# Performance work log

Measured on AMD Instinct MI355X. Metric: run time of the kernel, lower is better.

## Reference

```python
import math
import jax, jax.numpy as jnp
from jax import lax
import numpy as np

D_MODEL = 1024
BATCH = 2
SEQ = 8192
DEPTH = 2

HEAD_DIM = 64
N_RET = 6
N_NSA = 6
N_KV = 2
HPG = N_NSA // N_KV
N_GM = 4
GM_DIM = 64
RET_W = N_RET * HEAD_DIM
NSA_W = N_NSA * HEAD_DIM
GM_W = N_GM * GM_DIM
MIX_W = RET_W + NSA_W + GM_W
RET_CHUNK = 128
CMP_LEN = 32
CMP_STRIDE = 16
SEL_BLOCK = 64
N_SEL = 16
WINDOW = 512
Q_BLOCK = 128
GM_CHUNK = 128
N_BUCKETS = 32
MAX_DISTANCE = 128
ROPE_THETA = 10000.0
D_FF = -(-8 * D_MODEL // (3 * 256)) * 256
SPLIT_SIZES = (RET_W, RET_W, RET_W, RET_W, NSA_W, 3 * 2 * N_KV * HEAD_DIM, 3 * N_NSA, 2 * GM_W)
IN_W = sum(SPLIT_SIZES)
EPS = 1e-6
BIG = 1e9
NEG = -1e30


def rms_norm(x, gain=None):
    xf = x.astype(jnp.float32)
    y = xf * lax.rsqrt(jnp.mean(xf * xf, axis=-1, keepdims=True) + EPS)
    if gain is not None:
        y = y * gain.astype(jnp.float32)
    return y.astype(x.dtype)


def rope(x, pos):
    half = x.shape[-1] // 2
    inv = ROPE_THETA ** (-jnp.arange(half, dtype=jnp.float32) / half)
    ang = pos.astype(jnp.float32)[:, None] * inv[None, :]
    cos = jnp.cos(ang)[None, :, None, :]
    sin = jnp.sin(ang)[None, :, None, :]
    x1 = x[..., :half].astype(jnp.float32)
    x2 = x[..., half:].astype(jnp.float32)
    return jnp.concatenate([x1 * cos - x2 * sin, x2 * cos + x1 * sin], axis=-1).astype(x.dtype)


def t5_bucket(dist):
    n = jnp.maximum(dist, 0)
    max_exact = N_BUCKETS // 2
    nf = jnp.maximum(n, 1).astype(jnp.float32)
    large = max_exact + (jnp.log(nf / max_exact) / math.log(MAX_DISTANCE / max_exact)
                         * (N_BUCKETS - max_exact)).astype(jnp.int32)
    large = jnp.minimum(large, N_BUCKETS - 1)
    return jnp.where(n < max_exact, n, large)


def masked_softmax(logits, mask):
    s = jnp.where(mask, logits.astype(jnp.float32), NEG)
    return jax.nn.softmax(s, axis=-1) * mask


def retention(q, k, v, g):
    B, T, H, d = q.shape
    C = RET_CHUNK
    nc = T // C
    f32 = jnp.float32
    to_chunks = lambda a: a.astype(f32).reshape(B, nc, C, H, d).transpose(0, 3, 1, 2, 4)
    qc, kc, vc = to_chunks(q), to_chunks(k * d ** -0.5), to_chunks(v)
    log_gamma = jnp.log(1.0 - 2.0 ** (-5.0 - jnp.arange(H, dtype=f32)))
    idx = jnp.arange(C, dtype=f32)
    diff = idx[:, None] - idx[None, :]
    decay = jnp.where(diff >= 0, jnp.exp(jnp.maximum(diff, 0.0)[None] * log_gamma[:, None, None]), 0.0)
    scores = jnp.einsum('bhcnd,bhcmd->bhcnm', qc, kc) * decay[:, None]
    inner = jnp.einsum('bhcnm,bhcme->bhcne', scores, vc)
    zeta = jnp.exp((C - 1 - idx)[None, :] * log_gamma[:, None])
    xi = jnp.exp((idx + 1)[None, :] * log_gamma[:, None])
    chunk_decay = jnp.exp(C * log_gamma)

    def step(R, kv):
        kt, vt = kv
        R_new = chunk_decay[None, :, None, None] * R + jnp.einsum('bhmd,bhme->bhde', kt * zeta[None, :, :, None], vt)
        return R_new, R

    R0 = jnp.zeros((B, H, d, d), f32)
    _, R_prev = lax.scan(step, R0, (kc.transpose(2, 0, 1, 3, 4), vc.transpose(2, 0, 1, 3, 4)))
    cross = jnp.einsum('bhcnd,cbhde->bhcne', qc, R_prev) * xi[None, :, None, :, None]
    o = (inner + cross).transpose(0, 2, 3, 1, 4).reshape(B, T, H, d)
    o = rms_norm(o) * jax.nn.silu(g.astype(f32))
    return o.reshape(B, T, H * d).astype(q.dtype)


def nsa(q, kv, gates, q_gain, k_gain, cmp_pe, cmp_w1, cmp_w2, rel_bias):
    B, T, _, d = q.shape
    out_dtype = q.dtype
    q = rms_norm(q, q_gain) * d ** -0.5
    q = q.reshape(B, T, N_KV, HPG, d).transpose(0, 2, 3, 1, 4)
    kv = kv.transpose(2, 3, 0, 4, 1, 5)

    n_cmp = (T - CMP_LEN) // CMP_STRIDE + 1
    blk_idx = np.arange(n_cmp)[:, None] * CMP_STRIDE + np.arange(CMP_LEN)[None, :]

    def compress(a, j):
        blocks = a[:, :, blk_idx] + cmp_pe[j]
        flat = blocks.reshape(B, N_KV, n_cmp, CMP_LEN * d)
        return jax.nn.gelu(flat @ cmp_w1[j]) @ cmp_w2[j]

    k_cmp = rms_norm(compress(kv[0, 0], 0), k_gain[0])
    v_cmp = compress(kv[0, 1], 1)
    cmp_end = jnp.asarray(blk_idx[:, -1], jnp.int32)

    n_slc = T // SEL_BLOCK
    n_sel = min(N_SEL, n_slc)
    k_sel = rms_norm(kv[1, 0], k_gain[1]).reshape(B, N_KV, n_slc, SEL_BLOCK, d)
    v_sel = kv[1, 1].reshape(B, N_KV, n_slc, SEL_BLOCK, d)
    cs = np.arange(n_cmp)[:, None] * CMP_STRIDE
    ss = np.arange(n_slc)[None, :] * SEL_BLOCK
    overlap = np.clip(np.minimum(cs + CMP_LEN, ss + SEL_BLOCK) - np.maximum(cs, ss), 0, None) // CMP_STRIDE
    overlap = jnp.asarray(overlap, jnp.float32)

    pad = ((0, 0), (0, 0), (WINDOW, 0), (0, 0))
    k_win = jnp.pad(rms_norm(kv[2, 0], k_gain[2]), pad)
    v_win = jnp.pad(kv[2, 1], pad)

    gates_t = jax.nn.sigmoid(gates.astype(jnp.float32)).reshape(B, T, N_KV, HPG, 3).transpose(0, 2, 3, 1, 4)
    bias_tab = rel_bias.reshape(N_BUCKETS, N_KV, HPG)
    bi = jnp.arange(B)[:, None, None, None]
    gi = jnp.arange(N_KV)[None, :, None, None]
    K_SEL = n_sel * SEL_BLOCK

    def block(i):
        q0 = i * Q_BLOCK
        qb = lax.dynamic_slice_in_dim(q, q0, Q_BLOCK, axis=3)
        t = q0 + jnp.arange(Q_BLOCK, dtype=jnp.int32)

        dist_c = t[:, None] - cmp_end[None, :]
        bias_c = bias_tab[t5_bucket(dist_c)].transpose(2, 3, 0, 1)
        s_c = jnp.einsum('bghqd,bgnd->bghqn', qb, k_cmp) + bias_c
        p_c = masked_softmax(s_c, dist_c >= 0)
        o_c = jnp.einsum('bghqn,bgnd->bghqd', p_c, v_cmp)

        imp = jnp.einsum('bghqn,nj->bgqj', p_c, overlap)
        cur = (t // SEL_BLOCK)[:, None]
        j = jnp.arange(n_slc)[None, :]
        imp = jnp.where((j == 0) | (j == cur) | (j == cur - 1), BIG, imp)
        imp = jnp.where(j > cur, -BIG, imp)
        _, sel = lax.top_k(imp, n_sel)
        ks = k_sel[bi, gi, sel].reshape(B, N_KV, Q_BLOCK, K_SEL, d)
        vs = v_sel[bi, gi, sel].reshape(B, N_KV, Q_BLOCK, K_SEL, d)
        pos = sel[..., None] * SEL_BLOCK + jnp.arange(SEL_BLOCK, dtype=jnp.int32)
        dist_s = (t[None, None, :, None, None] - pos).reshape(B, N_KV, Q_BLOCK, K_SEL)
        bias_s = bias_tab[t5_bucket(dist_s), gi].transpose(0, 1, 4, 2, 3)
        s_s = jnp.einsum('bghqd,bgqkd->bghqk', qb, ks) + bias_s
        p_s = masked_softmax(s_s, (dist_s >= 0)[:, :, None])
        o_s = jnp.einsum('bghqk,bgqkd->bghqd', p_s, vs)

        kw = lax.dynamic_slice_in_dim(k_win, q0, WINDOW + Q_BLOCK, axis=2)
        vw = lax.dynamic_slice_in_dim(v_win, q0, WINDOW + Q_BLOCK, axis=2)
        s_pos = q0 - WINDOW + jnp.arange(WINDOW + Q_BLOCK, dtype=jnp.int32)
        dist_w = t[:, None] - s_pos[None, :]
        mask_w = (dist_w >= 0) & (dist_w < WINDOW) & (s_pos[None, :] >= 0)
        bias_w = bias_tab[t5_bucket(dist_w)].transpose(2, 3, 0, 1)
        s_w = jnp.einsum('bghqd,bgkd->bghqk', qb, kw) + bias_w
        p_w = masked_softmax(s_w, mask_w)
        o_w = jnp.einsum('bghqk,bgkd->bghqd', p_w, vw)

        g = lax.dynamic_slice_in_dim(gates_t, q0, Q_BLOCK, axis=3)
        return g[..., 0:1] * o_c + g[..., 1:2] * o_s + g[..., 2:3] * o_w

    out = lax.map(block, jnp.arange(T // Q_BLOCK, dtype=jnp.int32))
    return out.transpose(1, 0, 4, 2, 3, 5).reshape(B, T, N_NSA * d).astype(out_dtype)


def spatial_gating(z, ws, b):
    B, T, _ = z.shape
    nch = T // GM_CHUNK
    z = jax.nn.gelu(z)
    u, v = jnp.split(z, 2, axis=-1)
    v = rms_norm(v.reshape(B, nch, GM_CHUNK, N_GM, GM_DIM))
    causal = jnp.tril(jnp.ones((GM_CHUNK, GM_CHUNK), ws.dtype))
    sv = jnp.einsum('gts,bcsgd->bctgd', ws * causal, v) + b.T[None, None, :, :, None]
    return (u.reshape(B, nch, GM_CHUNK, N_GM, GM_DIM) * sv).reshape(B, T, GM_W)


def setup_inputs(seed: int = 0) -> dict:
    key = jax.random.key(seed)
    ks = jax.random.split(key, 16)
    f32 = jnp.float32
    nrm = lambda k, shape, scale: jax.random.normal(k, shape, f32) * scale
    return {
        "x": nrm(ks[0], (BATCH, SEQ, D_MODEL), 1.0),
        "attn_norm": 1.0 + nrm(ks[1], (DEPTH, D_MODEL), 0.02),
        "w_in": nrm(ks[2], (DEPTH, D_MODEL, IN_W), D_MODEL ** -0.5),
        "w_out": nrm(ks[3], (DEPTH, MIX_W, D_MODEL), MIX_W ** -0.5),
        "nsa_q_gain": 1.0 + nrm(ks[4], (DEPTH, HEAD_DIM), 0.02),
        "nsa_k_gain": 1.0 + nrm(ks[5], (DEPTH, 3, HEAD_DIM), 0.02),
        "cmp_pe": nrm(ks[6], (DEPTH, 2, CMP_LEN, HEAD_DIM), 0.1),
        "cmp_w1": nrm(ks[7], (DEPTH, 2, CMP_LEN * HEAD_DIM, HEAD_DIM), (CMP_LEN * HEAD_DIM) ** -0.5),
        "cmp_w2": nrm(ks[8], (DEPTH, 2, HEAD_DIM, HEAD_DIM), HEAD_DIM ** -0.5),
        "gm_ws": nrm(ks[9], (DEPTH, N_GM, GM_CHUNK, GM_CHUNK), GM_CHUNK ** -0.5),
        "gm_b": 1.0 + nrm(ks[10], (DEPTH, N_GM, GM_CHUNK), 0.02),
        "ffn_norm": 1.0 + nrm(ks[11], (DEPTH, D_MODEL), 0.02),
        "w_gate_up": nrm(ks[12], (DEPTH, D_MODEL, 2 * D_FF), D_MODEL ** -0.5),
        "w_down": nrm(ks[13], (DEPTH, D_FF, D_MODEL), D_FF ** -0.5),
        "rel_bias": nrm(ks[14], (N_BUCKETS, N_NSA), 0.5),
    }


def reference(x, attn_norm, w_in, w_out, nsa_q_gain, nsa_k_gain, cmp_pe, cmp_w1, cmp_w2,
              gm_ws, gm_b, ffn_norm, w_gate_up, w_down, rel_bias):
    B, T, _ = x.shape
    pos = jnp.arange(T, dtype=jnp.int32)
    split_points = [int(s) for s in np.cumsum(SPLIT_SIZES)[:-1]]
    for l in range(DEPTH):
        h = rms_norm(x, attn_norm[l])
        proj = h @ w_in[l]
        r_q, r_k, r_v, r_g, n_q, n_kv, n_g, gm_z = jnp.split(proj, split_points, axis=-1)
        hs = (B, T, N_RET, HEAD_DIM)
        ret_o = retention(rope(r_q.reshape(hs), pos), rope(r_k.reshape(hs), pos),
                          r_v.reshape(hs), r_g.reshape(hs))
        nsa_o = nsa(n_q.reshape(B, T, N_NSA, HEAD_DIM),
                    n_kv.reshape(B, T, 3, 2, N_KV, HEAD_DIM),
                    n_g.reshape(B, T, N_NSA, 3),
                    nsa_q_gain[l], nsa_k_gain[l], cmp_pe[l], cmp_w1[l], cmp_w2[l], rel_bias)
        gm_o = spatial_gating(gm_z, gm_ws[l], gm_b[l])
        mix = jnp.concatenate([ret_o, nsa_o.astype(ret_o.dtype), gm_o.astype(ret_o.dtype)], axis=-1)
        x = x + (mix @ w_out[l]).astype(x.dtype)
        h = rms_norm(x, ffn_norm[l])
        gate, up = jnp.split(h @ w_gate_up[l], 2, axis=-1)
        x = x + ((jax.nn.silu(gate) * up) @ w_down[l]).astype(x.dtype)
    return x
```

## Files before the change

kernel.hip:

```cpp
#include <hip/hip_runtime.h>
#include <hip/hip_cooperative_groups.h>
#include <stdint.h>
#include <stdio.h>
namespace cg = cooperative_groups;
namespace pg8 {
#define PG8_LAS __attribute__((address_space(3)))
typedef unsigned short bf16_t;
typedef short bf16x8 __attribute__((ext_vector_type(8)));
typedef float f32x4 __attribute__((ext_vector_type(4)));
typedef unsigned u32x4 __attribute__((ext_vector_type(4)));
constexpr int BM = 256, BK = 64, HALF = 128, HTB = HALF * BK * 2  , STAGE_BYTES = 8 * HTB, NXCD = 8, WGM = 8;

__host__ __device__ __forceinline__ int lds_byte(int r, int c) { const int st = (r >> 4) * 2 + (c >> 5), rr = r & 15, cc = c & 31, ob = rr * 64 + cc * 2; return st * 1024 + (ob ^ (((ob >> 9) & 1) << 5)); }
__host__ __device__ __forceinline__ void stage_rc(int b, int& R, int& C) { const int st = b / 1024, sb = b % 1024, swz = sb ^ (((sb >> 9) & 1) << 5); R = (st >> 1) * 16 + swz / 64; C = (st & 1) * 32 + (swz % 64) / 2; }
__host__ __device__ __forceinline__ int perm32(int rho) { const int n = rho >> 4, i = rho & 15; return 8 * (i >> 2) + 4 * n + (i & 3); }

struct Unit { int pm, pn; };
struct Gemm { const bf16_t* A; const bf16_t* Bt; int M, N, K; };

struct StaticOrder {
    int nM, nN, nwg, G, c;
    __host__ __device__ void init(int M, int N, int G_, int c_) { nM = M / BM; nN = N / BM; nwg = nM * nN; G = G_; c = c_; }
    __host__ __device__ bool next(int i, Unit& u) const {
        const long L = (long)i * G + c; if (L >= nwg) return false;
// ... 565 lines not shown
  asm volatile("s_waitcnt lgkmcnt(0)\n\ts_barrier" ::: "memory");
#undef DMA_K
#undef DMA_V
#undef ROT
#undef EX
#undef SELBIT
#undef PKW
#undef PAF
#undef VFR
#undef VRD
#undef KRD
#undef ENDW
#undef GAPA
#undef GAPB
#undef STEP
}
#undef SBAR
#undef PIN
#undef MFMA
#undef WAIT_BAR
#undef MX3
}

__device__ __forceinline__ float ret_loggamma(int h) { return log1pf(-exp2f(-5.f - (float)h)); }
__device__ __forceinline__ void ret_kv_item(const Cx& cx, const P& p, int item, float* sm) {
  const int c = item & 63, bh = item >> 6, b = bh / 6, h = bh % 6, tid = cx.tid;
  const bf16_t* HB = (const bf16_t*)(p.ws + OFF_HB);
  const bf16_t* Kp = HB + ((size_t)(6 + h) * M_ + b * T_ + c * 128) * 64;
  const bf16_t* Vp = HB + ((size_t)(12 + h) * M_ + b * T_ + c * 128) * 64;
  float* Ks = sm; float* Vs = sm + 8192;
  const float lg = ret_loggamma(h);
  for (int i = tid; i < 8192; i += NTHR) { const int m = i >> 6; Ks[i] = bf2f(Kp[i]) * expf((float)(127 - m) * lg); Vs[i] = bf2f(Vp[i]); }
  __syncthreads();
  const int d = tid >> 3, e0 = (tid & 7) * 8;
  float acc[8];
#pragma unroll
  for (int j = 0; j < 8; ++j) acc[j] = 0.f;
  for (int m = 0; m < 128; ++m) { const float kd = Ks[m * 64 + d];
#pragma unroll
    for (int j = 0; j < 8; ++j) acc[j] += kd * Vs[m * 64 + e0 + j]; }
  float* S = (float*)(p.ws + OFF_RS) + (size_t)item * 4096 + d * 64 + e0;
#pragma unroll
  for (int j = 0; j < 8; ++j) S[j] = acc[j];
}
__device__ __forceinline__ void ph_scan(const Cx& cx, const P& p) {
  float* S = (float*)(p.ws + OFF_RS);
  for (int i = cx.bid * NTHR + cx.tid; i < 12 * 4096; i += cx.G * NTHR) {
    const int bh = i >> 12, de = i & 4095, h = bh % 6;
    const float cd = expf(128.f * ret_loggamma(h));
    float R = 0.f;
    for (int c = 0; c < 64; ++c) { float* q = S + ((size_t)(bh * 64 + c) * 4096 + de); const float kv = *q; *q = R; R = cd * R + kv; }
  }
}
__device__ __forceinline__ void ret_out_item(const Cx& cx, const P& p, int item, float* sm) {
  const int c = item & 63, bh = item >> 6, b = bh / 6, h = bh % 6, tid = cx.tid;
  const bf16_t* HB = (const bf16_t*)(p.ws + OFF_HB);
  const size_t r0 = (size_t)b * T_ + c * 128;
  const bf16_t* Qp = HB + ((size_t)(0 + h) * M_ + r0) * 64;
  const bf16_t* Kp = HB + ((size_t)(6 + h) * M_ + r0) * 64;
  const bf16_t* Vp = HB + ((size_t)(12 + h) * M_ + r0) * 64;
  const bf16_t* Gp = HB + ((size_t)(18 + h) * M_ + r0) * 64;
  const float* R = (const float*)(p.ws + OFF_RS) + (size_t)item * 4096;
  float* Qs = sm;
  float* red = sm + 128 * 65;
  bf16_t* Ks = (bf16_t*)(red + 512);
  bf16_t* Vs = Ks + 8192;
  const float lg = ret_loggamma(h);
  for (int i = tid; i < 8192; i += NTHR) { Ks[i] = Kp[i]; Vs[i] = Vp[i]; Qs[(i >> 6) * 65 + (i & 63)] = bf2f(Qp[i]); }
  __syncthreads();
  const int n = tid & 127, qt = tid >> 7;
  const float* qr = Qs + n * 65;
  float o[16];
#pragma unroll
  for (int j = 0; j < 16; ++j) o[j] = 0.f;
  for (int m = 0; m <= n; ++m) {
    float s = 0.f;
#pragma unroll 8
    for (int d = 0; d < 64; ++d) s += qr[d] * bf2f(Ks[m * 64 + d]);
    s *= expf((float)(n - m) * lg);
#pragma unroll
    for (int j = 0; j < 16; ++j) o[j] += s * bf2f(Vs[m * 64 + qt * 16 + j]);
  }
  const float xi = expf((float)(n + 1) * lg);
  for (int d = 0; d < 64; ++d) { const float qd = qr[d] * xi;
#pragma unroll
    for (int j = 0; j < 16; ++j) o[j] += qd * R[d * 64 + qt * 16 + j]; }
  float ss = 0.f;
#pragma unroll
  for (int j = 0; j < 16; ++j) ss += o[j] * o[j];
  red[tid] = ss;
  __syncthreads();
  const float rs = rsqrtf(((red[n] + red[n + 128]) + (red[n + 256] + red[n + 384])) * (1.f / 64.f) + EPS);
  bf16_t* mix = (bf16_t*)(p.ws + OFF_MIX) + (r0 + n) * D_ + h * 64 + qt * 16;
#pragma unroll
  for (int j = 0; j < 16; ++j) { const float g = bf2f(Gp[n * 64 + qt * 16 + j]); mix[j] = f2bf(o[j] * rs * (g * sigmoidf(g))); }
}
__device__ __forceinline__ void gmlp_item(const Cx& cx, const P& p, int layer, int item, float* sm) {
  const int g = item & 3, bc = item >> 2, tid = cx.tid;
  const size_t r0 = (size_t)bc * 128;
  const bf16_t* HB = (const bf16_t*)(p.ws + OFF_HB);
  const bf16_t* Up = HB + ((size_t)(42 + g) * M_ + r0) * 64;
  const bf16_t* Vp = HB + ((size_t)(46 + g) * M_ + r0) * 64;
  float* Vs = sm;
  for (int i = tid; i < 8192; i += NTHR) Vs[i] = bf2f(Vp[i]);
  __syncthreads();
  const int t = tid >> 2, qt = tid & 3;
  const float* wrow = p.gm_ws + ((size_t)(layer * 4 + g) * 128 + t) * 128;
  float acc[16];
#pragma unroll
  for (int j = 0; j < 16; ++j) acc[j] = 0.f;
  for (int s = 0; s <= t; ++s) { const float w = wrow[s];
#pragma unroll
    for (int j = 0; j < 16; ++j) acc[j] += w * Vs[s * 64 + qt * 16 + j]; }
  const float bias = p.gm_b[(layer * 4 + g) * 128 + t];
  bf16_t* mix = (bf16_t*)(p.ws + OFF_MIX) + (r0 + t) * D_ + 768 + g * 64 + qt * 16;
#pragma unroll
  for (int j = 0; j < 16; ++j) mix[j] = f2bf(bf2f(Up[t * 64 + qt * 16 + j]) * (acc[j] + bias));
}
__device__ __forceinline__ void cmp_item(const Cx& cx, const P& p, int layer, int item, float* sm) {
  const int o8 = item & 63, j = (item >> 6) & 1, bg = item >> 7, b = bg >> 1, g = bg & 1, tid = cx.tid;
  const int slot = 30 + j * 2 + g;
  const bf16_t* src = (const bf16_t*)(p.ws + OFF_HB) + ((size_t)slot * M_ + (size_t)b * T_) * 64;
  float* xs = sm; float* pes = sm + 144 * 64; float* hid = pes + 2048;
  const int tok0 = 128 * o8;
  for (int i = tid; i < 144 * 64; i += NTHR) { const int tok = tok0 + (i >> 6); xs[i] = (tok < T_) ? bf2f(src[(size_t)tok * 64 + (i & 63)]) : 0.f; }
  for (int i = tid; i < 2048; i += NTHR) pes[i] = p.cmp_pe[(size_t)(layer * 2 + j) * 2048 + i];
  __syncthreads();
  const int f = tid & 63, nq = tid >> 6;
  const float* w1 = p.cmp_w1 + (size_t)(layer * 2 + j) * 2048 * 64;
  float a0 = 0.f;
  for (int i = 0; i < 2048; ++i) { const int l = i >> 6, d = i & 63; a0 += (xs[(16 * nq + l) * 64 + d] + pes[i]) * w1[(size_t)i * 64 + f]; }
  hid[nq * 64 + f] = gelu_tanh(a0);
  __syncthreads();
  const float* w2 = p.cmp_w2 + (size_t)(layer * 2 + j) * 4096;
  float o0 = 0.f;
  for (int ff = 0; ff < 64; ++ff) o0 += hid[nq * 64 + ff] * w2[ff * 64 + f];
  if (j == 0) { const float s0 = wave_sum(o0 * o0); o0 = o0 * rsqrtf(s0 * (1.f / 64.f) + EPS) * p.k_gain[(layer * 3 + 0) * 64 + f]; }
  bf16_t* dst = (bf16_t*)(p.ws + (j == 0 ? OFF_KC : OFF_VC)) + (size_t)bg * 512 * 64;
  const int n0 = 8 * o8 + nq;
  dst[(size_t)n0 * 64 + f] = (n0 < 511) ? f2bf(o0) : (bf16_t)0;
}
#define L2E 1.4426950408889634f
__device__ __forceinline__ void topk_unit(const Cx& cx, const P& p, int u, char* lds) {
  using att::bf16x8; using att::f32x16;
  const int tid = cx.tid, lane = tid & 63, r32 = lane & 31, hi = lane >> 5, wid = cx.wv, grp = wid & 3, half = wid >> 2;
  const int qb = 63 - (u >> 2), bg = u & 3, b = bg >> 1, g = bg & 1, q0 = qb * 128;
  const int ntile64 = ((((q0 + 127) >> 4) + 1) + 63) >> 6;
  const bf16_t* KCb = (const bf16_t*)(p.ws + OFF_KC) + (size_t)bg * 512 * 64;
  const unsigned lds0 = (unsigned)(uintptr_t)lds;
  constexpr int L_IMP = 65536, L_LSUM = 131072 + 1024, L_TAB = 139264;
  for (int i = tid; i < ntile64 * 512; i += NTHR) { const int n = i >> 3, c = i & 7;
    *(u32x4*)(lds + (n >> 6) * 8192 + c * 1024 + (n & 63) * 16) = *(const u32x4*)(KCb + (size_t)n * 64 + c * 8); }
  float* tabw = (float*)(lds + L_TAB);
  for (int i = tid; i < 3 * 115; i += NTHR) { const int h = i / 115, k = i % 115; tabw[i] = ((const float*)(p.ws + OFF_BTAB))[(g * 3 + h) * 768 + k]; }
  float* impw = (float*)(lds + L_IMP) + wid * 2048;
#pragma unroll
  for (int s2 = 0; s2 < 32; ++s2) impw[s2 * 64 + lane] = 0.f;
  __syncthreads();
  const __attribute__((address_space(3))) float* tab = (const __attribute__((address_space(3))) float*)(uintptr_t)(lds0 + L_TAB);
  const att::lds_cptr kp0 = (att::lds_cptr)(uintptr_t)lds0 + hi * 1024 + r32 * 16;
  const int tq0 = q0 + grp * 32, t = tq0 + r32, cur = tq0 >> 6;
  const int NT32 = ((tq0 >> 4) + 1 + 31) >> 5;
  const int Th = (NT32 + 1) >> 1, T0 = half ? Th : 0, T1 = half ? NT32 : Th;
  const int nfar = (tq0 - 144) >> 4;
  const int Tnear0 = (nfar >= 31) ? ((nfar - 31) >> 5) + 1 : 0;
  const bf16_t* HB = (const bf16_t*)(p.ws + OFF_HB);
  float b31[3];
#pragma unroll
  for (int h = 0; h < 3; ++h) b31[h] = p.rel_bias[31 * 6 + g * 3 + h] * L2E;
  const int dl0 = t - 31 - 64 * hi;
  f32x16 zero16 = f32x16{}; asm volatile("" : "+v"(zero16));
#define TK_SCORES(T, h, sv) do { const att::lds_cptr kp_ = kp0 + ((T) >> 1) * 8192 + ((T) & 1) * 512; \
    const bf16x8 k0_ = *(const __attribute__((address_space(3))) bf16x8*)(kp_), k1_ = *(const __attribute__((address_space(3))) bf16x8*)(kp_ + 2048), \
                 k2_ = *(const __attribute__((address_space(3))) bf16x8*)(kp_ + 4096), k3_ = *(const __attribute__((address_space(3))) bf16x8*)(kp_ + 6144); \
    sv = __builtin_amdgcn_mfma_f32_32x32x16_bf16(k0_, qr[0], zero16, 0, 0, 0); sv = __builtin_amdgcn_mfma_f32_32x32x16_bf16(k1_, qr[1], sv, 0, 0, 0); \
    sv = __builtin_amdgcn_mfma_f32_32x32x16_bf16(k2_, qr[2], sv, 0, 0, 0); sv = __builtin_amdgcn_mfma_f32_32x32x16_bf16(k3_, qr[3], sv, 0, 0, 0); \
    if ((T) >= Tnear0) { const int dl_ = dl0 - 512 * (T); _Pragma("unroll") for (int r = 0; r < 16; ++r) { const int c_ = (r & 3) + 8 * (r >> 2); sv[r] = __builtin_amdgcn_exp2f(sv[r] + tab[(h) * 115 + 1 + min(max(dl_ - 16 * c_, -1), 113)]); } } \
    else { _Pragma("unroll") for (int r = 0; r < 16; ++r) sv[r] = __builtin_amdgcn_exp2f(sv[r] + b31[h]); } } while (0)
  float U[3][32]; float l[3];
#pragma unroll
  for (int h = 0; h < 3; ++h) {
    const bf16_t* Qh = HB + ((size_t)(24 + g * 3 + h) * M_ + (size_t)b * T_ + tq0) * 64;
    bf16x8 qr[4];
#pragma unroll
    for (int d0 = 0; d0 < 4; ++d0) qr[d0] = *reinterpret_cast<const bf16x8*>(Qh + (size_t)r32 * 64 + d0 * 16 + hi * 8);
    float lh = 0.f, carry = 0.f;
    if (half == 1 && T0 < T1) { f32x16 sv; TK_SCORES(T0 - 1, h, sv); carry = __shfl_xor(sv[15], 32); }
#pragma unroll
    for (int tt = 0; tt < 8; ++tt) {
      const int T = T0 + tt;
      if (T < T1) {
        f32x16 sv; TK_SCORES(T, h, sv);
        float body[4], pt[4], a = 0.f;
#pragma unroll
        for (int g4 = 0; g4 < 4; ++g4) { const float s3 = (sv[4 * g4] + sv[4 * g4 + 1]) + sv[4 * g4 + 2]; body[g4] = 2.f * s3 + sv[4 * g4 + 3]; a += s3 + sv[4 * g4 + 3]; }
        lh += a;
#pragma unroll
        for (int k = 0; k < 4; ++k) pt[k] = __shfl_xor(sv[4 * k + 3], 32);
        U[h][tt * 4 + 0] = body[0] + (hi ? pt[0] : carry); U[h][tt * 4 + 1] = body[1] + (hi ? pt[1] : pt[0]);
        U[h][tt * 4 + 2] = body[2] + (hi ? pt[2] : pt[1]); U[h][tt * 4 + 3] = body[3] + (hi ? pt[3] : pt[2]);
        carry = pt[3];
      } else { U[h][tt * 4 + 0] = 0.f; U[h][tt * 4 + 1] = 0.f; U[h][tt * 4 + 2] = 0.f; U[h][tt * 4 + 3] = 0.f; }
    }
    l[h] = lh;
  }
  { float* ls = (float*)(lds + L_LSUM);
#pragma unroll
    for (int h = 0; h < 3; ++h) ls[((grp * 2 + half) * 3 + h) * 64 + lane] = l[h]; }
  __syncthreads();
  { const float* ls = (const float*)(lds + L_LSUM); float rl[3];
#pragma unroll
    for (int h = 0; h < 3; ++h) { float lt = ls[((grp * 2 + 0) * 3 + h) * 64 + lane] + ls[((grp * 2 + 1) * 3 + h) * 64 + lane]; lt += __shfl_xor(lt, 32); rl[h] = (lt > 0.f) ? 1.f / lt : 0.f; }
#pragma unroll
    for (int i = 0; i < 32; ++i) impw[i * 64 + lane] = (U[0][i] * rl[0] + U[1][i] * rl[1]) + U[2][i] * rl[2]; }
#undef TK_SCORES
  __syncthreads();
  if (half == 0) {
    const float* ia = (const float*)(lds + L_IMP) + wid * 2048 + lane; const float* ibp = ia + 4 * 2048;
    unsigned v[64];
#pragma unroll
    for (int i = 0; i < 64; ++i) { const int sl = i & 31; const int j = 8 * (((i < 32) ? 0 : Th) + (sl >> 2)) + 2 * (sl & 3) + hi;
      const float x = (i < 32) ? ia[sl * 64] : ibp[sl * 64]; v[i] = (j >= 1 && j <= cur - 2) ? __float_as_uint(x) : 0u; }
    unsigned tau = 0u;
    if (cur >= 16) {
      unsigned thr = 0x7fffffffu;
#pragma unroll 1
      for (int rnd = 0; rnd < 13; ++rnd) {
        unsigned m0 = 0u, m1 = 0u, m2 = 0u, m3 = 0u;
#pragma unroll
        for (int i = 0; i < 64; i += 4) { m0 = max(m0, (v[i] < thr) ? v[i] : 0u); m1 = max(m1, (v[i + 1] < thr) ? v[i + 1] : 0u); m2 = max(m2, (v[i + 2] < thr) ? v[i + 2] : 0u); m3 = max(m3, (v[i + 3] < thr) ? v[i + 3] : 0u); }
        unsigned m = max(max(m0, m1), max(m2, m3));
        m = max(m, (unsigned)__shfl_xor((int)m, 32));
        thr = m;
      }
      tau = thr;
    }
    unsigned w0 = 0u, w1 = 0u, w2 = 0u, w3 = 0u;
#pragma unroll
    for (int i = 0; i < 64; ++i) { const int sl = i & 31; const int j = 8 * (((i < 32) ? 0 : Th) + (sl >> 2)) + 2 * (sl & 3) + hi;
      const bool ok = (j >= 1 && j <= cur - 2) && (v[i] >= tau); const unsigned m = ok ? (1u << (j & 31)) : 0u; const int wq = j >> 5;
      w0 |= (wq == 0) ? m : 0u; w1 |= (wq == 1) ? m : 0u; w2 |= (wq == 2) ? m : 0u; w3 |= (wq == 3) ? m : 0u; }
    w0 |= (unsigned)__shfl_xor((int)w0, 32); w1 |= (unsigned)__shfl_xor((int)w1, 32); w2 |= (unsigned)__shfl_xor((int)w2, 32); w3 |= (unsigned)__shfl_xor((int)w3, 32);
#pragma unroll
    for (int f = 0; f < 3; ++f) { const int jf = (f == 0) ? 0 : (f == 1) ? cur - 1 : cur; if (jf >= 0) { const unsigned m = 1u << (jf & 31); const int wq = jf >> 5;
        w0 |= (wq == 0) ? m : 0u; w1 |= (wq == 1) ? m : 0u; w2 |= (wq == 2) ? m : 0u; w3 |= (wq == 3) ? m : 0u; } }
    if (hi == 0) *(uint4*)((unsigned*)(p.ws + OFF_SELQ) + ((size_t)bg * T_ + t) * 4) = make_uint4(w0, w1, w2, w3);
  }
  __syncthreads();
}
__device__ __forceinline__ void nsa_unit(const Cx& cx, const P& p, int u, char* lds) {
  const int tid = cx.tid, lane = tid & 63, r32 = lane & 31, wid = tid >> 6;
  const int qb = 31 - u / 12, bgh = u % 12, b = bgh / 6, g = (bgh / 3) & 1, h = bgh % 3, head = g * 3 + h;
  const size_t rowb = (size_t)b * T_; const int q0 = qb * 256;
  const bf16_t* HB = (const bf16_t*)(p.ws + OFF_HB);
  const bf16_t* Qrows = HB + ((size_t)(24 + head) * M_ + rowb + q0) * 64;
  const float* gate0 = (const float*)(p.ws + OFF_GATES) + (rowb + q0) * 24 + head * 3;
  float* tabw = (float*)(lds + att::LDS_TAB);
  const float b31 = p.rel_bias[31 * 6 + head] * L2E;
  { const uint4 mq = *(const uint4*)((const unsigned*)(p.ws + OFF_SELQ) + ((size_t)(b * 2 + g) * T_ + q0 + wid * 32 + r32) * 4);
    unsigned* sw = (unsigned*)(lds + att::LDS_SELW) + wid * 128;
    const int nblk = 4 * qb + 4;
#pragma unroll
    for (int w4 = 0; w4 < 4; ++w4) { const unsigned w = (w4 == 0) ? mq.x : (w4 == 1) ? mq.y : (w4 == 2) ? mq.z : mq.w;
      if (32 * w4 < nblk) { for (int j = 0; j < 32; ++j) { const unsigned long long bal = __ballot((w >> j) & 1u); if (lane == 0) sw[32 * w4 + j] = (unsigned)bal; } } } }
  const float* btab = (const float*)(p.ws + OFF_BTAB) + head * 768;
  if (tid < 115) tabw[tid] = btab[tid];
  att::nsa_pass<0>(tid, Qrows, HB + ((size_t)(34 + g) * M_ + rowb) * 64, HB + ((size_t)(36 + g) * M_ + rowb) * 64, 4 * qb + 4, q0, b31, gate0 + 1, lds, true);
  for (int i = tid; i < 514; i += NTHR) tabw[i] = btab[128 + i];
  { const int t0 = (qb >= 2) ? 4 * qb - 8 : 0;
// ... 59 lines not shown
      for (int k = 0; k < 16; ++k) { RT[o0 + (size_t)(c0 + k) * 4096] = f2bf(R * g1); R = cd * R + kv[k]; }
    }
  }
}
__device__ __forceinline__ void ret_out_unit(const Cx& cx, const P& p, int u, char* lds) {
  const int tid = cx.tid, lane = tid & 63, r32 = lane & 31, hi = lane >> 5, wid = cx.wv;
  const int bh = u >> 5, cp = u & 31, b = bh / 6, h = bh % 6;
  const size_t r0 = (size_t)b * T_ + cp * 256;
  const bf16_t* HB = (const bf16_t*)(p.ws + OFF_HB);
  const bf16_t* Qp = HB + ((size_t)(0 + h) * M_ + r0) * 64; const bf16_t* Kp = HB + ((size_t)(6 + h) * M_ + r0) * 64;
  const bf16_t* Vp = HB + ((size_t)(12 + h) * M_ + r0) * 64; const bf16_t* Gp = HB + ((size_t)(18 + h) * M_ + r0) * 64;
  const unsigned lds0 = (unsigned)(uintptr_t)lds;
#pragma unroll
  for (int i = 0; i < 4; ++i) { dma_k_tile(Kp + (size_t)i * 4096, lds0 + i * 8192, lane, wid); dma_v_tile(Vp + (size_t)i * 4096, lds0 + 32768 + i * 8192, lane, wid); }
  const int ch = wid >> 2, rt = wid & 3, rw = ch * 128 + rt * 32;
  bf16x8 qr[4], rtf[2][4];
  const bf16_t* RT = (const bf16_t*)(p.ws + OFF_RT) + ((size_t)bh * 64 + cp * 2 + ch) * 4096;
#pragma unroll
  for (int d0 = 0; d0 < 4; ++d0) qr[d0] = *reinterpret_cast<const bf16x8*>(Qp + (size_t)(rw + r32) * 64 + d0 * 16 + hi * 8);
#pragma unroll
  for (int eb = 0; eb < 2; ++eb)
#pragma unroll
    for (int ks = 0; ks < 4; ++ks) rtf[eb][ks] = *reinterpret_cast<const bf16x8*>(RT + (size_t)(32 * eb + r32) * 64 + 16 * ks + 8 * hi);
  MX_WAIT_ALL();
  f32x16 o[2]; o[0] = f32x16{}; o[1] = f32x16{};
  const f32x16 zero16 = f32x16{};
  const int n = rt * 32 + r32;
  for (int kt = 0; kt <= (rt >> 1); ++kt) {
    const int tile = ch * 2 + kt;
    const lds_cptr kp = (lds_cptr)(uintptr_t)(lds0 + tile * 8192) + hi * 1024 + r32 * 16;
    f32x16 p0 = MX_MFMA(kfrag(kp, 0, 0), qr[0], zero16), p1 = MX_MFMA(kfrag(kp, 0, 1), qr[0], zero16);
#pragma unroll
    for (int d0 = 1; d0 < 4; ++d0) { p0 = MX_MFMA(kfrag(kp, d0, 0), qr[d0], p0); p1 = MX_MFMA(kfrag(kp, d0, 1), qr[d0], p1); }
    if (kt == (rt >> 1)) {
#pragma unroll
      for (int r = 0; r < 16; ++r) { const int m = 64 * kt + att::crow(r, hi); if (m > n) p0[r] = 0.f; if (m + 32 > n) p1[r] = 0.f; }
    }
    u32x4 pw0, pw1, pw2, pw3;
    pw0 = (u32x4){att::cvtpk(p0[0], p0[1]), att::cvtpk(p0[2], p0[3]), att::cvtpk(p0[4], p0[5]), att::cvtpk(p0[6], p0[7])};
    pw1 = (u32x4){att::cvtpk(p0[8], p0[9]), att::cvtpk(p0[10], p0[11]), att::cvtpk(p0[12], p0[13]), att::cvtpk(p0[14], p0[15])};
    pw2 = (u32x4){att::cvtpk(p1[0], p1[1]), att::cvtpk(p1[2], p1[3]), att::cvtpk(p1[4], p1[5]), att::cvtpk(p1[6], p1[7])};
    pw3 = (u32x4){att::cvtpk(p1[8], p1[9]), att::cvtpk(p1[10], p1[11]), att::cvtpk(p1[12], p1[13]), att::cvtpk(p1[14], p1[15])};
    const lds_cptr vp = (lds_cptr)(uintptr_t)(lds0 + 32768 + tile * 8192) + vlane_off(lane);
#pragma unroll
    for (int d0 = 0; d0 < 2; ++d0) {
      o[d0] = MX_MFMA(__builtin_bit_cast(bf16x8, pw0), vfrag(vp, 4 * d0 + 0), o[d0]); o[d0] = MX_MFMA(__builtin_bit_cast(bf16x8, pw1), vfrag(vp, 4 * d0 + 1), o[d0]);
      o[d0] = MX_MFMA(__builtin_bit_cast(bf16x8, pw2), vfrag(vp, 4 * d0 + 2), o[d0]); o[d0] = MX_MFMA(__builtin_bit_cast(bf16x8, pw3), vfrag(vp, 4 * d0 + 3), o[d0]); }
  }
#pragma unroll
  for (int eb = 0; eb < 2; ++eb)
#pragma unroll
    for (int ks = 0; ks < 4; ++ks) o[eb] = MX_MFMA(qr[ks], rtf[eb][ks], o[eb]);
  float* stg = (float*)(lds + 65536) + wid * 2048;
#pragma unroll
  for (int r = 0; r < 16; ++r) { const int orow = att::crow(r, hi); stg[orow * 64 + r32] = o[0][r]; stg[orow * 64 + 32 + r32] = o[1][r]; }
  asm volatile("s_waitcnt lgkmcnt(0)" ::: "memory");
  bf16_t* mix = (bf16_t*)(p.ws + OFF_MIX) + (r0 + rw) * D_ + h * 64;
#pragma unroll
  for (int i = 0; i < 4; ++i) { const int row = i * 8 + (lane >> 3), c8 = lane & 7;
    const f32x4 a0 = *(const f32x4*)(stg + row * 64 + c8 * 8), a1 = *(const f32x4*)(stg + row * 64 + c8 * 8 + 4);
    float ss = (a0[0] * a0[0] + a0[1] * a0[1]) + (a0[2] * a0[2] + a0[3] * a0[3]) + (a1[0] * a1[0] + a1[1] * a1[1]) + (a1[2] * a1[2] + a1[3] * a1[3]);
    ss += __shfl_xor(ss, 1); ss += __shfl_xor(ss, 2); ss += __shfl_xor(ss, 4);
    const float rs = rsqrtf(ss * (1.f / 64.f) + EPS);
    const u32x4 gw = *(const u32x4*)(Gp + (size_t)(rw + row) * 64 + c8 * 8);
    float gv[8] = {__uint_as_float(gw.x << 16), __uint_as_float(gw.x & 0xffff0000u), __uint_as_float(gw.y << 16), __uint_as_float(gw.y & 0xffff0000u),
                   __uint_as_float(gw.z << 16), __uint_as_float(gw.z & 0xffff0000u), __uint_as_float(gw.w << 16), __uint_as_float(gw.w & 0xffff0000u)};
    float ov[8] = {a0[0], a0[1], a0[2], a0[3], a1[0], a1[1], a1[2], a1[3]};
#pragma unroll
    for (int k = 0; k < 8; ++k) ov[k] = ov[k] * rs * (gv[k] * sigmoidf(gv[k]));
    u32x4 w; w.x = pk2(ov[0], ov[1]); w.y = pk2(ov[2], ov[3]); w.z = pk2(ov[4], ov[5]); w.w = pk2(ov[6], ov[7]);
    *(u32x4*)(mix + (size_t)row * D_ + c8 * 8) = w; }
  MX_WAIT_ALL();
}
__device__ __forceinline__ void gmlp_unit(const Cx& cx, const P& p, int layer, int u, char* lds) {
  const int tid = cx.tid, lane = tid & 63, r32 = lane & 31, hi = lane >> 5, wid = cx.wv;
  const int g = u & 3, bc = u >> 2; const size_t r0 = (size_t)bc * 128;
  const bf16_t* HB = (const bf16_t*)(p.ws + OFF_HB);
  const bf16_t* Up = HB + ((size_t)(42 + g) * M_ + r0) * 64; const bf16_t* Vp = HB + ((size_t)(46 + g) * M_ + r0) * 64;
  const unsigned lds0 = (unsigned)(uintptr_t)lds;
  dma_v_tile(Vp, lds0, lane, wid); dma_v_tile(Vp + 4096, lds0 + 8192, lane, wid);
  const int rt = wid & 3, dh = wid >> 2;
  const bf16_t* Wr = (const bf16_t*)(p.ws + OFF_WSB) + ((size_t)(layer * 4 + g) * 128 + rt * 32 + r32) * 128;
  MX_WAIT_ALL();
  f32x16 acc = f32x16{};
  for (int ks = 0; ks < 2 * rt + 2; ++ks) {
    const uint2 alo = *(const uint2*)(Wr + 16 * ks + 4 * hi), ahi = *(const uint2*)(Wr + 16 * ks + 8 + 4 * hi);
    const u32x4 aw = (u32x4){alo.x, alo.y, ahi.x, ahi.y};
    const lds_cptr vp = (lds_cptr)(uintptr_t)(lds0 + (ks >> 2) * 8192) + vlane_off(lane);
    acc = MX_MFMA(__builtin_bit_cast(bf16x8, aw), vfrag(vp, 4 * dh + (ks & 3)), acc);
  }
  float* stg = (float*)(lds + 16384) + wid * 1024;
#pragma unroll
  for (int r = 0; r < 16; ++r) stg[att::crow(r, hi) * 32 + r32] = acc[r];
  asm volatile("s_waitcnt lgkmcnt(0)" ::: "memory");
  bf16_t* mix = (bf16_t*)(p.ws + OFF_MIX) + (r0 + rt * 32) * D_ + 768 + g * 64 + dh * 32;
#pragma unroll
  for (int i = 0; i < 2; ++i) { const int row = i * 16 + (lane >> 2), c8 = lane & 3, t = rt * 32 + row;
    const f32x4 a0 = *(const f32x4*)(stg + row * 32 + c8 * 8), a1 = *(const f32x4*)(stg + row * 32 + c8 * 8 + 4);
    const float bias = p.gm_b[(layer * 4 + g) * 128 + t];
    const u32x4 uw = *(const u32x4*)(Up + (size_t)t * 64 + dh * 32 + c8 * 8);
    u32x4 w; w.x = pk2(__uint_as_float(uw.x << 16) * (a0[0] + bias), __uint_as_float(uw.x & 0xffff0000u) * (a0[1] + bias));
    w.y = pk2(__uint_as_float(uw.y << 16) * (a0[2] + bias), __uint_as_float(uw.y & 0xffff0000u) * (a0[3] + bias));
    w.z = pk2(__uint_as_float(uw.z << 16) * (a1[0] + bias), __uint_as_float(uw.z & 0xffff0000u) * (a1[1] + bias));
    w.w = pk2(__uint_as_float(uw.w << 16) * (a1[2] + bias), __uint_as_float(uw.w & 0xffff0000u) * (a1[3] + bias));
    *(u32x4*)(mix + (size_t)row * D_ + c8 * 8) = w; }
  MX_WAIT_ALL();
}
__device__ __forceinline__ void cmp_unit(const Cx& cx, const P& p, int layer, int u, char* lds) {
  const int tid = cx.tid, lane = tid & 63, r32 = lane & 31, hi = lane >> 5, wid = cx.wv;
  const int nt = u & 15, bgj = u >> 4, bg = bgj >> 1, j = bgj & 1, b = bg >> 1, g = bg & 1;
  const int nrow = min(nt * 32 + r32, 510);
  const bf16_t* xf = (const bf16_t*)(p.ws + OFF_HB) + ((size_t)(30 + j * 2 + g) * M_ + (size_t)b * T_) * 64 + (size_t)nrow * 1024;
  const bf16_t* W1T = (const bf16_t*)(p.ws + OFF_W1T) + (size_t)(layer * 2 + j) * 64 * 2048;
  f32x16 acc[2]; acc[0] = f32x16{}; acc[1] = f32x16{};
#pragma unroll 4
  for (int ks = 0; ks < 16; ++ks) { const int i0 = 256 * wid + 16 * ks + 8 * hi;
    const bf16x8 bx = *reinterpret_cast<const bf16x8*>(xf + i0);
    const bf16x8 a0 = *reinterpret_cast<const bf16x8*>(W1T + (size_t)r32 * 2048 + i0), a1 = *reinterpret_cast<const bf16x8*>(W1T + (size_t)(32 + r32) * 2048 + i0);
    acc[0] = MX_MFMA(a0, bx, acc[0]); acc[1] = MX_MFMA(a1, bx, acc[1]); }
  float* red = (float*)lds;
#pragma unroll
  for (int fb = 0; fb < 2; ++fb)
#pragma unroll
// ... 218 lines not shown
```

Measured before the change: 1.415 ms.

## Pair top-k score MFMAs, split selection across lanes, prefetch gate and up tiles

Deletes the unused scalar retention, gMLP and compression item paths. In the top-k unit, score MFMAs are issued for two key blocks at a time to raise instruction-level parallelism, and the top-k threshold search is split across all lanes (32 values per lane instead of 64, plus an extra shuffle) rather than running only in half of the waves. It also prefetches the retention gate tile and the gMLP up/bias values into registers before the MFMA loop so their global loads overlap with compute. The cost is higher register pressure and more complex lane mapping in the selection step.

New measurement: 1.402 ms. No clear change (-1.0%).

```diff
diff --git a/kernel.hip b/kernel.hip
--- a/kernel.hip
+++ b/kernel.hip
@@ -611,124 +611,6 @@
 #undef MX3
 }
 
-__device__ __forceinline__ float ret_loggamma(int h) { return log1pf(-exp2f(-5.f - (float)h)); }
-__device__ __forceinline__ void ret_kv_item(const Cx& cx, const P& p, int item, float* sm) {
-  const int c = item & 63, bh = item >> 6, b = bh / 6, h = bh % 6, tid = cx.tid;
-  const bf16_t* HB = (const bf16_t*)(p.ws + OFF_HB);
-  const bf16_t* Kp = HB + ((size_t)(6 + h) * M_ + b * T_ + c * 128) * 64;
-  const bf16_t* Vp = HB + ((size_t)(12 + h) * M_ + b * T_ + c * 128) * 64;
-  float* Ks = sm; float* Vs = sm + 8192;
-  const float lg = ret_loggamma(h);
-  for (int i = tid; i < 8192; i += NTHR) { const int m = i >> 6; Ks[i] = bf2f(Kp[i]) * expf((float)(127 - m) * lg); Vs[i] = bf2f(Vp[i]); }
-  __syncthreads();
-  const int d = tid >> 3, e0 = (tid & 7) * 8;
-  float acc[8];
-#pragma unroll
-  for (int j = 0; j < 8; ++j) acc[j] = 0.f;
-  for (int m = 0; m < 128; ++m) { const float kd = Ks[m * 64 + d];
-#pragma unroll
-    for (int j = 0; j < 8; ++j) acc[j] += kd * Vs[m * 64 + e0 + j]; }
-  float* S = (float*)(p.ws + OFF_RS) + (size_t)item * 4096 + d * 64 + e0;
-#pragma unroll
-  for (int j = 0; j < 8; ++j) S[j] = acc[j];
-}
-__device__ __forceinline__ void ph_scan(const Cx& cx, const P& p) {
-  float* S = (float*)(p.ws + OFF_RS);
-  for (int i = cx.bid * NTHR + cx.tid; i < 12 * 4096; i += cx.G * NTHR) {
-    const int bh = i >> 12, de = i & 4095, h = bh % 6;
-    const float cd = expf(128.f * ret_loggamma(h));
-    float R = 0.f;
-    for (int c = 0; c < 64; ++c) { float* q = S + ((size_t)(bh * 64 + c) * 4096 + de); const float kv = *q; *q = R; R = cd * R + kv; }
-  }
-}
-__device__ __forceinline__ void ret_out_item(const Cx& cx, const P& p, int item, float* sm) {
-  const int c = item & 63, bh = item >> 6, b = bh / 6, h = bh % 6, tid = cx.tid;
-  const bf16_t* HB = (const bf16_t*)(p.ws + OFF_HB);
-  const size_t r0 = (size_t)b * T_ + c * 128;
-  const bf16_t* Qp = HB + ((size_t)(0 + h) * M_ + r0) * 64;
-  const bf16_t* Kp = HB + ((size_t)(6 + h) * M_ + r0) * 64;
-  const bf16_t* Vp = HB + ((size_t)(12 + h) * M_ + r0) * 64;
-  const bf16_t* Gp = HB + ((size_t)(18 + h) * M_ + r0) * 64;
-  const float* R = (const float*)(p.ws + OFF_RS) + (size_t)item * 4096;
-  float* Qs = sm;
-  float* red = sm + 128 * 65;
-  bf16_t* Ks = (bf16_t*)(red + 512);
-  bf16_t* Vs = Ks + 8192;
-  const float lg = ret_loggamma(h);
-  for (int i = tid; i < 8192; i += NTHR) { Ks[i] = Kp[i]; Vs[i] = Vp[i]; Qs[(i >> 6) * 65 + (i & 63)] = bf2f(Qp[i]); }
-  __syncthreads();
-  const int n = tid & 127, qt = tid >> 7;
-  const float* qr = Qs + n * 65;
-  float o[16];
-#pragma unroll
-  for (int j = 0; j < 16; ++j) o[j] = 0.f;
-  for (int m = 0; m <= n; ++m) {
-    float s = 0.f;
-#pragma unroll 8
-    for (int d = 0; d < 64; ++d) s += qr[d] * bf2f(Ks[m * 64 + d]);
-    s *= expf((float)(n - m) * lg);
-#pragma unroll
-    for (int j = 0; j < 16; ++j) o[j] += s * bf2f(Vs[m * 64 + qt * 16 + j]);
-  }
-  const float xi = expf((float)(n + 1) * lg);
-  for (int d = 0; d < 64; ++d) { const float qd = qr[d] * xi;
-#pragma unroll
-    for (int j = 0; j < 16; ++j) o[j] += qd * R[d * 64 + qt * 16 + j]; }
-  float ss = 0.f;
-#pragma unroll
-  for (int j = 0; j < 16; ++j) ss += o[j] * o[j];
-  red[tid] = ss;
-  __syncthreads();
-  const float rs = rsqrtf(((red[n] + red[n + 128]) + (red[n + 256] + red[n + 384])) * (1.f / 64.f) + EPS);
-  bf16_t* mix = (bf16_t*)(p.ws + OFF_MIX) + (r0 + n) * D_ + h * 64 + qt * 16;
-#pragma unroll
-  for (int j = 0; j < 16; ++j) { const float g = bf2f(Gp[n * 64 + qt * 16 + j]); mix[j] = f2bf(o[j] * rs * (g * sigmoidf(g))); }
-}
-__device__ __forceinline__ void gmlp_item(const Cx& cx, const P& p, int layer, int item, float* sm) {
-  const int g = item & 3, bc = item >> 2, tid = cx.tid;
-  const size_t r0 = (size_t)bc * 128;
-  const bf16_t* HB = (const bf16_t*)(p.ws + OFF_HB);
-  const bf16_t* Up = HB + ((size_t)(42 + g) * M_ + r0) * 64;
-  const bf16_t* Vp = HB + ((size_t)(46 + g) * M_ + r0) * 64;
-  float* Vs = sm;
-  for (int i = tid; i < 8192; i += NTHR) Vs[i] = bf2f(Vp[i]);
-  __syncthreads();
-  const int t = tid >> 2, qt = tid & 3;
-  const float* wrow = p.gm_ws + ((size_t)(layer * 4 + g) * 128 + t) * 128;
-  float acc[16];
-#pragma unroll
-  for (int j = 0; j < 16; ++j) acc[j] = 0.f;
-  for (int s = 0; s <= t; ++s) { const float w = wrow[s];
-#pragma unroll
-    for (int j = 0; j < 16; ++j) acc[j] += w * Vs[s * 64 + qt * 16 + j]; }
-  const float bias = p.gm_b[(layer * 4 + g) * 128 + t];
-  bf16_t* mix = (bf16_t*)(p.ws + OFF_MIX) + (r0 + t) * D_ + 768 + g * 64 + qt * 16;
-#pragma unroll
-  for (int j = 0; j < 16; ++j) mix[j] = f2bf(bf2f(Up[t * 64 + qt * 16 + j]) * (acc[j] + bias));
-}
-__device__ __forceinline__ void cmp_item(const Cx& cx, const P& p, int layer, int item, float* sm) {
-  const int o8 = item & 63, j = (item >> 6) & 1, bg = item >> 7, b = bg >> 1, g = bg & 1, tid = cx.tid;
-  const int slot = 30 + j * 2 + g;
-  const bf16_t* src = (const bf16_t*)(p.ws + OFF_HB) + ((size_t)slot * M_ + (size_t)b * T_) * 64;
-  float* xs = sm; float* pes = sm + 144 * 64; float* hid = pes + 2048;
-  const int tok0 = 128 * o8;
-  for (int i = tid; i < 144 * 64; i += NTHR) { const int tok = tok0 + (i >> 6); xs[i] = (tok < T_) ? bf2f(src[(size_t)tok * 64 + (i & 63)]) : 0.f; }
-  for (int i = tid; i < 2048; i += NTHR) pes[i] = p.cmp_pe[(size_t)(layer * 2 + j) * 2048 + i];
-  __syncthreads();
-  const int f = tid & 63, nq = tid >> 6;
-  const float* w1 = p.cmp_w1 + (size_t)(layer * 2 + j) * 2048 * 64;
-  float a0 = 0.f;
-  for (int i = 0; i < 2048; ++i) { const int l = i >> 6, d = i & 63; a0 += (xs[(16 * nq + l) * 64 + d] + pes[i]) * w1[(size_t)i * 64 + f]; }
-  hid[nq * 64 + f] = gelu_tanh(a0);
-  __syncthreads();
-  const float* w2 = p.cmp_w2 + (size_t)(layer * 2 + j) * 4096;
-  float o0 = 0.f;
-  for (int ff = 0; ff < 64; ++ff) o0 += hid[nq * 64 + ff] * w2[ff * 64 + f];
-  if (j == 0) { const float s0 = wave_sum(o0 * o0); o0 = o0 * rsqrtf(s0 * (1.f / 64.f) + EPS) * p.k_gain[(layer * 3 + 0) * 64 + f]; }
-  bf16_t* dst = (bf16_t*)(p.ws + (j == 0 ? OFF_KC : OFF_VC)) + (size_t)bg * 512 * 64;
-  const int n0 = 8 * o8 + nq;
-  dst[(size_t)n0 * 64 + f] = (n0 < 511) ? f2bf(o0) : (bf16_t)0;
-}
 #define L2E 1.4426950408889634f
 __device__ __forceinline__ void topk_unit(const Cx& cx, const P& p, int u, char* lds) {
   using att::bf16x8; using att::f32x16;
@@ -775,22 +657,36 @@
     for (int d0 = 0; d0 < 4; ++d0) qr[d0] = *reinterpret_cast<const bf16x8*>(Qh + (size_t)r32 * 64 + d0 * 16 + hi * 8);
     float lh = 0.f, carry = 0.f;
     if (half == 1 && T0 < T1) { f32x16 sv; TK_SCORES(T0 - 1, h, sv); carry = __shfl_xor(sv[15], 32); }
-#pragma unroll
-    for (int tt = 0; tt < 8; ++tt) {
-      const int T = T0 + tt;
-      if (T < T1) {
-        f32x16 sv; TK_SCORES(T, h, sv);
-        float body[4], pt[4], a = 0.f;
-#pragma unroll
-        for (int g4 = 0; g4 < 4; ++g4) { const float s3 = (sv[4 * g4] + sv[4 * g4 + 1]) + sv[4 * g4 + 2]; body[g4] = 2.f * s3 + sv[4 * g4 + 3]; a += s3 + sv[4 * g4 + 3]; }
-        lh += a;
-#pragma unroll
-        for (int k = 0; k < 4; ++k) pt[k] = __shfl_xor(sv[4 * k + 3], 32);
-        U[h][tt * 4 + 0] = body[0] + (hi ? pt[0] : carry); U[h][tt * 4 + 1] = body[1] + (hi ? pt[1] : pt[0]);
-        U[h][tt * 4 + 2] = body[2] + (hi ? pt[2] : pt[1]); U[h][tt * 4 + 3] = body[3] + (hi ? pt[3] : pt[2]);
-        carry = pt[3];
-      } else { U[h][tt * 4 + 0] = 0.f; U[h][tt * 4 + 1] = 0.f; U[h][tt * 4 + 2] = 0.f; U[h][tt * 4 + 3] = 0.f; }
+#define TK_FINISH(tt_, sv_) do { float body[4], pt[4], a_ = 0.f; \
+        _Pragma("unroll") for (int g4 = 0; g4 < 4; ++g4) { const float s3 = (sv_[4 * g4] + sv_[4 * g4 + 1]) + sv_[4 * g4 + 2]; body[g4] = 2.f * s3 + sv_[4 * g4 + 3]; a_ += s3 + sv_[4 * g4 + 3]; } \
+        lh += a_; \
+        _Pragma("unroll") for (int k = 0; k < 4; ++k) pt[k] = __shfl_xor(sv_[4 * k + 3], 32); \
+        U[h][(tt_) * 4 + 0] = body[0] + (hi ? pt[0] : carry); U[h][(tt_) * 4 + 1] = body[1] + (hi ? pt[1] : pt[0]); \
+        U[h][(tt_) * 4 + 2] = body[2] + (hi ? pt[2] : pt[1]); U[h][(tt_) * 4 + 3] = body[3] + (hi ? pt[3] : pt[2]); \
+        carry = pt[3]; } while (0)
+#pragma unroll
+    for (int tp = 0; tp < 4; ++tp) {
+      const int T = T0 + 2 * tp;
+      if (T + 1 < T1 && T + 1 < Tnear0) {
+        const att::lds_cptr ka_ = kp0 + (T >> 1) * 8192 + (T & 1) * 512, kb_ = kp0 + ((T + 1) >> 1) * 8192 + ((T + 1) & 1) * 512;
+        f32x16 sa, sb;
+        { const bf16x8 a0 = *(const __attribute__((address_space(3))) bf16x8*)(ka_), a1 = *(const __attribute__((address_space(3))) bf16x8*)(ka_ + 2048), a2 = *(const __attribute__((address_space(3))) bf16x8*)(ka_ + 4096), a3 = *(const __attribute__((address_space(3))) bf16x8*)(ka_ + 6144);
+          const bf16x8 b0 = *(const __attribute__((address_space(3))) bf16x8*)(kb_), b1 = *(const __attribute__((address_space(3))) bf16x8*)(kb_ + 2048), b2 = *(const __attribute__((address_space(3))) bf16x8*)(kb_ + 4096), b3 = *(const __attribute__((address_space(3))) bf16x8*)(kb_ + 6144);
+          sa = __builtin_amdgcn_mfma_f32_32x32x16_bf16(a0, qr[0], zero16, 0, 0, 0); sb = __builtin_amdgcn_mfma_f32_32x32x16_bf16(b0, qr[0], zero16, 0, 0, 0);
+          sa = __builtin_amdgcn_mfma_f32_32x32x16_bf16(a1, qr[1], sa, 0, 0, 0);     sb = __builtin_amdgcn_mfma_f32_32x32x16_bf16(b1, qr[1], sb, 0, 0, 0);
+          sa = __builtin_amdgcn_mfma_f32_32x32x16_bf16(a2, qr[2], sa, 0, 0, 0);     sb = __builtin_amdgcn_mfma_f32_32x32x16_bf16(b2, qr[2], sb, 0, 0, 0);
+          sa = __builtin_amdgcn_mfma_f32_32x32x16_bf16(a3, qr[3], sa, 0, 0, 0);     sb = __builtin_amdgcn_mfma_f32_32x32x16_bf16(b3, qr[3], sb, 0, 0, 0); }
+#pragma unroll
+        for (int r = 0; r < 16; ++r) { sa[r] = __builtin_amdgcn_exp2f(sa[r] + b31[h]); sb[r] = __builtin_amdgcn_exp2f(sb[r] + b31[h]); }
+        TK_FINISH(2 * tp, sa); TK_FINISH(2 * tp + 1, sb);
+      } else {
+        if (T < T1) { f32x16 sv; TK_SCORES(T, h, sv); TK_FINISH(2 * tp, sv); }
+        else { U[h][tp * 8 + 0] = 0.f; U[h][tp * 8 + 1] = 0.f; U[h][tp * 8 + 2] = 0.f; U[h][tp * 8 + 3] = 0.f; }
+        if (T + 1 < T1) { f32x16 sv; TK_SCORES(T + 1, h, sv); TK_FINISH(2 * tp + 1, sv); }
+        else { U[h][tp * 8 + 4] = 0.f; U[h][tp * 8 + 5] = 0.f; U[h][tp * 8 + 6] = 0.f; U[h][tp * 8 + 7] = 0.f; }
+      }
     }
+#undef TK_FINISH
     l[h] = lh;
   }
   { float* ls = (float*)(lds + L_LSUM);
@@ -804,12 +700,13 @@
     for (int i = 0; i < 32; ++i) impw[i * 64 + lane] = (U[0][i] * rl[0] + U[1][i] * rl[1]) + U[2][i] * rl[2]; }
 #undef TK_SCORES
   __syncthreads();
-  if (half == 0) {
-    const float* ia = (const float*)(lds + L_IMP) + wid * 2048 + lane; const float* ibp = ia + 4 * 2048;
-    unsigned v[64];
-#pragma unroll
-    for (int i = 0; i < 64; ++i) { const int sl = i & 31; const int j = 8 * (((i < 32) ? 0 : Th) + (sl >> 2)) + 2 * (sl & 3) + hi;
-      const float x = (i < 32) ? ia[sl * 64] : ibp[sl * 64]; v[i] = (j >= 1 && j <= cur - 2) ? __float_as_uint(x) : 0u; }
+  {
+    const int qq = 16 * half + (lane & 15), part = lane >> 4, srcw = part >> 1, shi = part & 1;
+    const float* ip = (const float*)(lds + L_IMP) + (grp + 4 * srcw) * 2048 + qq + 32 * shi;
+    const int tbase = srcw ? Th : 0;
+    unsigned v[32];
+#pragma unroll
+    for (int i = 0; i < 32; ++i) { const int j = 8 * (tbase + (i >> 2)) + 2 * (i & 3) + shi; v[i] = (j >= 1 && j <= cur - 2) ? __float_as_uint(ip[i * 64]) : 0u; }
     unsigned tau = 0u;
     if (cur >= 16) {
       unsigned thr = 0x7fffffffu;
@@ -817,23 +714,24 @@
       for (int rnd = 0; rnd < 13; ++rnd) {
         unsigned m0 = 0u, m1 = 0u, m2 = 0u, m3 = 0u;
 #pragma unroll
-        for (int i = 0; i < 64; i += 4) { m0 = max(m0, (v[i] < thr) ? v[i] : 0u); m1 = max(m1, (v[i + 1] < thr) ? v[i + 1] : 0u); m2 = max(m2, (v[i + 2] < thr) ? v[i + 2] : 0u); m3 = max(m3, (v[i + 3] < thr) ? v[i + 3] : 0u); }
+        for (int i = 0; i < 32; i += 4) { m0 = max(m0, (v[i] < thr) ? v[i] : 0u); m1 = max(m1, (v[i + 1] < thr) ? v[i + 1] : 0u); m2 = max(m2, (v[i + 2] < thr) ? v[i + 2] : 0u); m3 = max(m3, (v[i + 3] < thr) ? v[i + 3] : 0u); }
         unsigned m = max(max(m0, m1), max(m2, m3));
-        m = max(m, (unsigned)__shfl_xor((int)m, 32));
+        m = max(m, (unsigned)__shfl_xor((int)m, 16)); m = max(m, (unsigned)__shfl_xor((int)m, 32));
         thr = m;
       }
       tau = thr;
     }
     unsigned w0 = 0u, w1 = 0u, w2 = 0u, w3 = 0u;
 #pragma unroll
-    for (int i = 0; i < 64; ++i) { const int sl = i & 31; const int j = 8 * (((i < 32) ? 0 : Th) + (sl >> 2)) + 2 * (sl & 3) + hi;
+    for (int i = 0; i < 32; ++i) { const int j = 8 * (tbase + (i >> 2)) + 2 * (i & 3) + shi;
       const bool ok = (j >= 1 && j <= cur - 2) && (v[i] >= tau); const unsigned m = ok ? (1u << (j & 31)) : 0u; const int wq = j >> 5;
       w0 |= (wq == 0) ? m : 0u; w1 |= (wq == 1) ? m : 0u; w2 |= (wq == 2) ? m : 0u; w3 |= (wq == 3) ? m : 0u; }
+    w0 |= (unsigned)__shfl_xor((int)w0, 16); w1 |= (unsigned)__shfl_xor((int)w1, 16); w2 |= (unsigned)__shfl_xor((int)w2, 16); w3 |= (unsigned)__shfl_xor((int)w3, 16);
     w0 |= (unsigned)__shfl_xor((int)w0, 32); w1 |= (unsigned)__shfl_xor((int)w1, 32); w2 |= (unsigned)__shfl_xor((int)w2, 32); w3 |= (unsigned)__shfl_xor((int)w3, 32);
 #pragma unroll
     for (int f = 0; f < 3; ++f) { const int jf = (f == 0) ? 0 : (f == 1) ? cur - 1 : cur; if (jf >= 0) { const unsigned m = 1u << (jf & 31); const int wq = jf >> 5;
         w0 |= (wq == 0) ? m : 0u; w1 |= (wq == 1) ? m : 0u; w2 |= (wq == 2) ? m : 0u; w3 |= (wq == 3) ? m : 0u; } }
-    if (hi == 0) *(uint4*)((unsigned*)(p.ws + OFF_SELQ) + ((size_t)bg * T_ + t) * 4) = make_uint4(w0, w1, w2, w3);
+    if (part == 0) *(uint4*)((unsigned*)(p.ws + OFF_SELQ) + ((size_t)bg * T_ + tq0 + qq) * 4) = make_uint4(w0, w1, w2, w3);
   }
   __syncthreads();
 }
@@ -939,6 +837,9 @@
   for (int eb = 0; eb < 2; ++eb)
 #pragma unroll
     for (int ks = 0; ks < 4; ++ks) rtf[eb][ks] = *reinterpret_cast<const bf16x8*>(RT + (size_t)(32 * eb + r32) * 64 + 16 * ks + 8 * hi);
+  u32x4 gwv[4];
+#pragma unroll
+  for (int i = 0; i < 4; ++i) gwv[i] = *(const u32x4*)(Gp + (size_t)(rw + i * 8 + (lane >> 3)) * 64 + (lane & 7) * 8);
   MX_WAIT_ALL();
   f32x16 o[2]; o[0] = f32x16{}; o[1] = f32x16{};
   const f32x16 zero16 = f32x16{};
@@ -979,7 +880,7 @@
     float ss = (a0[0] * a0[0] + a0[1] * a0[1]) + (a0[2] * a0[2] + a0[3] * a0[3]) + (a1[0] * a1[0] + a1[1] * a1[1]) + (a1[2] * a1[2] + a1[3] * a1[3]);
     ss += __shfl_xor(ss, 1); ss += __shfl_xor(ss, 2); ss += __shfl_xor(ss, 4);
     const float rs = rsqrtf(ss * (1.f / 64.f) + EPS);
-    const u32x4 gw = *(const u32x4*)(Gp + (size_t)(rw + row) * 64 + c8 * 8);
+    const u32x4 gw = gwv[i];
     float gv[8] = {__uint_as_float(gw.x << 16), __uint_as_float(gw.x & 0xffff0000u), __uint_as_float(gw.y << 16), __uint_as_float(gw.y & 0xffff0000u),
                    __uint_as_float(gw.z << 16), __uint_as_float(gw.z & 0xffff0000u), __uint_as_float(gw.w << 16), __uint_as_float(gw.w & 0xffff0000u)};
     float ov[8] = {a0[0], a0[1], a0[2], a0[3], a1[0], a1[1], a1[2], a1[3]};
@@ -998,6 +899,9 @@
   dma_v_tile(Vp, lds0, lane, wid); dma_v_tile(Vp + 4096, lds0 + 8192, lane, wid);
   const int rt = wid & 3, dh = wid >> 2;
   const bf16_t* Wr = (const bf16_t*)(p.ws + OFF_WSB) + ((size_t)(layer * 4 + g) * 128 + rt * 32 + r32) * 128;
+  u32x4 uwv[2]; float bsv[2];
+#pragma unroll
+  for (int i = 0; i < 2; ++i) { const int t = rt * 32 + i * 16 + (lane >> 2); uwv[i] = *(const u32x4*)(Up + (size_t)t * 64 + dh * 32 + (lane & 3) * 8); bsv[i] = p.gm_b[(layer * 4 + g) * 128 + t]; }
   MX_WAIT_ALL();
   f32x16 acc = f32x16{};
   for (int ks = 0; ks < 2 * rt + 2; ++ks) {
@@ -1014,8 +918,8 @@
 #pragma unroll
   for (int i = 0; i < 2; ++i) { const int row = i * 16 + (lane >> 2), c8 = lane & 3, t = rt * 32 + row;
     const f32x4 a0 = *(const f32x4*)(stg + row * 32 + c8 * 8), a1 = *(const f32x4*)(stg + row * 32 + c8 * 8 + 4);
-    const float bias = p.gm_b[(layer * 4 + g) * 128 + t];
-    const u32x4 uw = *(const u32x4*)(Up + (size_t)t * 64 + dh * 32 + c8 * 8);
+    const float bias = bsv[i];
+    const u32x4 uw = uwv[i];
     u32x4 w; w.x = pk2(__uint_as_float(uw.x << 16) * (a0[0] + bias), __uint_as_float(uw.x & 0xffff0000u) * (a0[1] + bias));
     w.y = pk2(__uint_as_float(uw.y << 16) * (a0[2] + bias), __uint_as_float(uw.y & 0xffff0000u) * (a0[3] + bias));
     w.z = pk2(__uint_as_float(uw.z << 16) * (a1[0] + bias), __uint_as_float(uw.z & 0xffff0000u) * (a1[1] + bias));
```
